# Kernel tuning notes

Measured on AMD Instinct MI355X. Metric: run time of the kernel, lower is better.

## Reference

```python
import math
import jax
import jax.numpy as jnp
from jax import lax

D_MODEL = 1024
BATCH = 8
SEQ = 4096
DEPTH = 4

GRID_W = 64
CTX_LEN = 256
N_MIXERS = 2
HEAD_DIM = 64
RWKV_HEADS = D_MODEL // HEAD_DIM
DECAY_LORA = 64
AAA_LORA = 64
MV_LORA = 32
GATE_LORA = 160
N_MIX_COEF = 6
DIFF_HEADS = D_MODEL // (2 * HEAD_DIM)
D_FF = 4 * D_MODEL
Q_BLOCK = 128
ROPE_THETA = 10000.0
ROPE_PAIRS = HEAD_DIM // 4
NORM_EPS = 1e-6
SUBLN_EPS = 1e-5
GN_EPS = 64e-5
N_RWKV = (DEPTH + 1) // 2
N_DIFF = DEPTH // 2
N_VRES = N_RWKV - 1


def _rmsnorm(x, g, eps=NORM_EPS):
    xf = x.astype(jnp.float32)
    y = xf * lax.rsqrt(jnp.mean(jnp.square(xf), axis=-1, keepdims=True) + eps)
    return (y * g).astype(x.dtype)


def _modulate(h, shift, scale):
    return h * (1 + scale) + shift


def _sqrelu_mlp(h, w1, w2):
    return jnp.square(jax.nn.relu(h @ w1)) @ w2


def _rope_tables(L):
    rows = L // GRID_W
    row = jnp.repeat(jnp.arange(rows, dtype=jnp.int32), GRID_W)
    col = jnp.tile(jnp.arange(GRID_W, dtype=jnp.int32), rows)
    inv = ROPE_THETA ** (-jnp.arange(ROPE_PAIRS, dtype=jnp.float32) / ROPE_PAIRS)
    ang_r = row.astype(jnp.float32)[:, None] * inv[None, :]
    ang_c = col.astype(jnp.float32)[:, None] * inv[None, :]
    return (jnp.cos(ang_r), jnp.sin(ang_r), jnp.cos(ang_c), jnp.sin(ang_c))


def _rope_half(x, cos, sin):
    x1, x2 = jnp.split(x, 2, axis=-1)
    return jnp.concatenate([x1 * cos - x2 * sin, x1 * sin + x2 * cos], axis=-1)


def _rope2d(x, rope):
    cos_r, sin_r, cos_c, sin_c = rope
    xr, xc = jnp.split(x, 2, axis=-1)
    return jnp.concatenate([_rope_half(xr, cos_r, sin_r), _rope_half(xc, cos_c, sin_c)], axis=-1).astype(x.dtype)


def _token_shift(h):
    z = jnp.zeros_like(h[:, :1])
    prev = jnp.concatenate([z, h[:, :-1]], axis=1)
    nxt = jnp.concatenate([h[:, 1:], z], axis=1)
    return 0.5 * (prev + nxt) - h


def _rwkv_features(h, mix, w_rkv, w0, w1, w2, a0, a1, a2, g1, g2, k_k, k_a, vres):
    B, T, _ = h.shape
    xx = _token_shift(h)
    xr, xw, xk, xv, xa, xg = (h + xx * mix[m] for m in range(N_MIX_COEF))
    r, k, v = jnp.einsum('sbtd,sde->sbte', jnp.stack([xr, xk, xv]), w_rkv)
    decays = tuple(
        jnp.exp(-jnp.exp(-jax.nn.softplus(-(w0[d] + jnp.tanh(xw @ w1[d]) @ w2[d]).astype(jnp.float32)) - 0.5))
        for d in range(2))
    gates = tuple(jax.nn.sigmoid(xg @ g1[d]) @ g2[d] for d in range(2))
    a = jax.nn.sigmoid(a0 + (xa @ a1) @ a2)
    if vres is not None:
        v_first, v0, v1, v2 = vres
        v = v + (v_first - v) * jax.nn.sigmoid(v0 + (xv @ v1) @ v2)
    kk = (k * k_k).reshape(B, T, RWKV_HEADS, HEAD_DIM)
    inv_norm = lax.rsqrt(jnp.maximum(jnp.sum(jnp.square(kk.astype(jnp.float32)), -1, keepdims=True), 1e-24))
    kk = (kk * inv_norm.astype(kk.dtype)).reshape(B, T, D_MODEL)
    k = k * (1 + (a - 1) * k_a)
    return (r, k, v, kk, a, decays, gates)


def _wkv_scan(r, decay, k, v, a_vec, b_vec, s0, reverse):
    B, T, _ = r.shape

    def to_steps(t):
        return jnp.moveaxis(t.astype(jnp.float32).reshape(B, T, RWKV_HEADS, HEAD_DIM), 1, 0)

    def step(S, inp):
        r_t, w_t, k_t, v_t, a_t, b_t = inp
        sa = jnp.einsum('bhvk,bhk->bhv', S, a_t)
        S = S * w_t[:, :, None, :] + sa[..., None] * b_t[:, :, None, :] + v_t[..., None] * k_t[:, :, None, :]
        return S, jnp.einsum('bhvk,bhk->bhv', S, r_t)

    s_fin, o = lax.scan(step, s0, tuple(to_steps(t) for t in (r, decay, k, v, a_vec, b_vec)), reverse=reverse)
    return s_fin, jnp.moveaxis(o, 0, 1).reshape(B, T, D_MODEL)


def _group_norm(o, g, b):
    B, T, _ = o.shape
    oh = o.astype(jnp.float32).reshape(B, T, RWKV_HEADS, HEAD_DIM)
    mu = jnp.mean(oh, axis=-1, keepdims=True)
    var = jnp.mean(jnp.square(oh - mu), axis=-1, keepdims=True)
    on = ((oh - mu) * lax.rsqrt(var + GN_EPS)).reshape(B, T, D_MODEL)
    return on * g + b


def _rwkv_output(f, o_f, o_b, r_k, ln_g, ln_b, w_o):
    r, k, v, _, _, _, gates = f
    B, T, _ = r.shape
    hs = (B, T, RWKV_HEADS, HEAD_DIM)
    bonus = (jnp.sum((r * k).reshape(hs) * r_k, axis=-1, keepdims=True) * v.reshape(hs)).reshape(B, T, D_MODEL)
    y_f = (_group_norm(o_f, ln_g, ln_b).astype(r.dtype) + bonus) * gates[0]
    y_b = (_group_norm(o_b, ln_g, ln_b).astype(r.dtype) + bonus) * gates[1]
    return (y_f + y_b) @ w_o


def _scan_dir(f, d, s_init, reverse):
    r, k, v, kk, a, decays, _ = f
    return _wkv_scan(r, decays[d], k, v, -kk, kk * a, s_init, reverse)


def _rwkv_mixer(h_lat, h_ctx, feat_params, out_params, vres_lat, vres_ctx, need_ctx_out):
    f_ctx = _rwkv_features(h_ctx, *feat_params, vres_ctx)
    f_lat = _rwkv_features(h_lat, *feat_params, vres_lat)
    s0 = jnp.zeros((h_lat.shape[0], RWKV_HEADS, HEAD_DIM, HEAD_DIM), jnp.float32)
    s_cf, o_cf = _scan_dir(f_ctx, 0, s0, False)
    _, o_lf = _scan_dir(f_lat, 0, s_cf, False)
    s_cb, o_cb = _scan_dir(f_ctx, 1, s0, True)
    _, o_lb = _scan_dir(f_lat, 1, s_cb, True)
    y_lat = _rwkv_output(f_lat, o_lf.astype(h_lat.dtype), o_lb.astype(h_lat.dtype), *out_params)
    y_ctx = _rwkv_output(f_ctx, o_cf.astype(h_ctx.dtype), o_cb.astype(h_ctx.dtype), *out_params) if need_ctx_out else None
    return y_lat, y_ctx, f_lat[2], f_ctx[2]


def _diff_attention(h_lat, h_ctx, w_qkv, w_o, lq1, lk1, lq2, lk2, subln_g, lambda_init, rope, need_ctx_out):
    B, L, _ = h_lat.shape

    def project(h):
        T = h.shape[1]
        q, k, v = jnp.split(h @ w_qkv, 3, axis=-1)
        q = q.reshape(B, T, DIFF_HEADS, 2, HEAD_DIM).transpose(0, 2, 3, 1, 4)
        k = k.reshape(B, T, DIFF_HEADS, 2, HEAD_DIM).transpose(0, 2, 3, 1, 4)
        v = v.reshape(B, T, DIFF_HEADS, 2 * HEAD_DIM).transpose(0, 2, 1, 3)
        return q, k, v

    q_l, k_l, v_l = project(h_lat)
    _, k_c, v_c = project(h_ctx) if not need_ctx_out else (None, None, None)
    if need_ctx_out:
        q_c, k_c, v_c = project(h_ctx)
    q_l = _rope2d(q_l, rope)
    k_l = _rope2d(k_l, rope)
    lam = (jnp.exp(jnp.sum(lq1 * lk1).astype(jnp.float32)) - jnp.exp(jnp.sum(lq2 * lk2).astype(jnp.float32))
           + lambda_init)
    scale = HEAD_DIM ** -0.5

    def combine(s):
        p = jax.nn.softmax(s.astype(jnp.float32) * scale, axis=-1)
        return p[:, :, 0] - lam * p[:, :, 1]

    def head_out(o):
        T = o.shape[1]
        o = _rmsnorm(o, subln_g, SUBLN_EPS) * (1 - lambda_init)
        return o.reshape(B, T, D_MODEL) @ w_o

    k_all = jnp.concatenate([k_l, k_c], axis=3)
    v_all = jnp.concatenate([v_l, v_c], axis=2)
    nb = L // Q_BLOCK
    q_blocks = q_l.reshape(B, DIFF_HEADS, 2, nb, Q_BLOCK, HEAD_DIM).transpose(3, 0, 1, 2, 4, 5)

    def block(qb):
        a = combine(jnp.einsum('bhsqd,bhskd->bhsqk', qb, k_all))
        return jnp.einsum('bhqk,bhkv->bhqv', a.astype(v_all.dtype), v_all)

    o_l = lax.map(block, q_blocks)
    o_l = o_l.transpose(1, 0, 3, 2, 4).reshape(B, L, DIFF_HEADS, 2 * HEAD_DIM)
    y_lat = head_out(o_l)
    y_ctx = None
    if need_ctx_out:
        a_c = combine(jnp.einsum('bhsqd,bhskd->bhsqk', q_c, k_c))
        o_c = jnp.einsum('bhqk,bhkv->bhqv', a_c.astype(v_c.dtype), v_c).transpose(0, 2, 1, 3)
        y_ctx = head_out(o_c)
    return y_lat, y_ctx


def setup_inputs(seed: int = 0) -> dict:
    key = jax.random.key(seed)
    ks = iter(jax.random.split(key, 48))
    D = D_MODEL

    def nrm(shape, s):
        return jax.random.normal(next(ks), shape, jnp.float32) * s

    def uni(shape, lo, hi):
        return jax.random.uniform(next(ks), shape, jnp.float32, lo, hi)

    return {
        'x': nrm((BATCH, SEQ, D), 1.0),
        'c': nrm((BATCH, D), 1.0),
        'ctx': nrm((BATCH, CTX_LEN, D), 1.0),
        'c_ctx': nrm((D,), 1.0),
        'ada_w': nrm((DEPTH, D, 6 * D), 0.5 * D ** -0.5),
        'ada_b': nrm((DEPTH, 6 * D), 0.01),
        'norm_g': 1.0 + nrm((DEPTH, 2, D), 0.02),
        'final_g': 1.0 + nrm((D,), 0.02),
        'rw_mix': uni((N_RWKV, N_MIX_COEF, D), 0.0, 1.0),
        'rw_w_rkv': nrm((N_RWKV, 3, D, D), D ** -0.5),
        'rw_w0': uni((N_RWKV, 2, D), -6.0, -1.0),
        'rw_w1': nrm((N_RWKV, 2, D, DECAY_LORA), D ** -0.5),
        'rw_w2': nrm((N_RWKV, 2, DECAY_LORA, D), 0.1 * DECAY_LORA ** -0.5),
        'rw_a0': nrm((N_RWKV, D), 0.1),
        'rw_a1': nrm((N_RWKV, D, AAA_LORA), D ** -0.5),
        'rw_a2': nrm((N_RWKV, AAA_LORA, D), 0.1 * AAA_LORA ** -0.5),
        'rw_g1': nrm((N_RWKV, 2, D, GATE_LORA), D ** -0.5),
        'rw_g2': nrm((N_RWKV, 2, GATE_LORA, D), GATE_LORA ** -0.5),
        'rw_kk': 0.85 + nrm((N_RWKV, D), 0.02),
        'rw_ka': 1.0 + nrm((N_RWKV, D), 0.02),
        'rw_rk': nrm((N_RWKV, RWKV_HEADS, HEAD_DIM), 0.1),
        'rw_ln_g': 1.0 + nrm((N_RWKV, D), 0.02),
        'rw_ln_b': nrm((N_RWKV, D), 0.01),
        'rw_w_o': nrm((N_RWKV, D, D), D ** -0.5),
        'rw_v0': 1.0 + nrm((N_VRES, D), 0.02),
        'rw_v1': nrm((N_VRES, D, MV_LORA), D ** -0.5),
        'rw_v2': nrm((N_VRES, MV_LORA, D), 0.1 * MV_LORA ** -0.5),
        'da_w_qkv': nrm((N_DIFF, D, 3 * D), D ** -0.5),
        'da_w_o': nrm((N_DIFF, D, D), D ** -0.5),
        'da_lq1': nrm((N_DIFF, HEAD_DIM), 0.1),
        'da_lk1': nrm((N_DIFF, HEAD_DIM), 0.1),
        'da_lq2': nrm((N_DIFF, HEAD_DIM), 0.1),
        'da_lk2': nrm((N_DIFF, HEAD_DIM), 0.1),
        'da_subln_g': 1.0 + nrm((N_DIFF, 2 * HEAD_DIM), 0.02),
        'mlp_w1': nrm((DEPTH, D, D_FF), D ** -0.5),
        'mlp_w2': nrm((DEPTH, D_FF, D), D_FF ** -0.5),
    }


def reference(x, c, ctx, c_ctx, ada_w, ada_b, norm_g, final_g,
              rw_mix, rw_w_rkv, rw_w0, rw_w1, rw_w2, rw_a0, rw_a1, rw_a2,
              rw_g1, rw_g2, rw_kk, rw_ka, rw_rk, rw_ln_g, rw_ln_b, rw_w_o,
              rw_v0, rw_v1, rw_v2,
              da_w_qkv, da_w_o, da_lq1, da_lk1, da_lq2, da_lk2, da_subln_g,
              mlp_w1, mlp_w2):
    L = x.shape[1]
    rope = _rope_tables(L)
    xc = ctx
    v_first_lat = None
    v_first_ctx = None
    for i in range(DEPTH):
        last = i == DEPTH - 1
        mod_lat = (jax.nn.silu(c) @ ada_w[i] + ada_b[i])[:, None, :]
        mod_ctx = jax.nn.silu(c_ctx) @ ada_w[i] + ada_b[i]
# ... rest of the reference not shown
```

## Files before the change

### kernel.hip

```cpp
#include <hip/hip_runtime.h>
#include <hip/hip_cooperative_groups.h>
#include <cstdio>
namespace cg = cooperative_groups;

#define DI __device__ __forceinline__
typedef unsigned short bf16_t;
using bf16x8 = __attribute__((ext_vector_type(8))) short;
using f32x16 = __attribute__((ext_vector_type(16))) float;
typedef __bf16 bfv2 __attribute__((ext_vector_type(2)));
typedef float fv2 __attribute__((ext_vector_type(2)));
#define MFMA32(a, b, c) __builtin_amdgcn_mfma_f32_32x32x16_bf16((a), (b), (c), 0, 0, 0)

constexpr int D = 1024, NB = 8, SL = 4096, CL = 256;
constexpr int NLAT = NB * SL, NCTX = NB * CL, NTOK = NLAT + NCTX;
constexpr int HROWS = NTOK / 2;
constexpr int TK = SL + CL;
constexpr size_t MiB = 1048576;
constexpr size_t OFF_W2 = 476 * MiB;
constexpr size_t OFF_W = 0, OFF_XC = 36 * MiB, OFF_MODS = 44 * MiB, OFF_MISC = 45 * MiB, OFF_VF = 46 * MiB, OFF_TR = 114 * MiB;
constexpr size_t W_RKV = 0;
constexpr size_t W_L1 = W_RKV + 3072ull * 2048;
constexpr size_t W_W2 = W_L1 + 640ull * 2048;
constexpr size_t W_A2 = W_W2 + 2ull * 65536;
constexpr size_t W_G2 = W_A2 + 65536;
constexpr size_t W_V2 = W_G2 + 2ull * 196608;
constexpr size_t W_WO = W_V2 + 65536;
constexpr size_t W_M1 = W_WO + 1048576;
constexpr size_t W_M2 = W_M1 + 4194304;
constexpr size_t W_QKV = 0;
constexpr size_t HALF_ARR = (size_t)HROWS * 1024 * 2;
constexpr size_t TR_HX = 0;
constexpr size_t TR_T1 = 2 * HALF_ARR;
constexpr size_t TR_R = TR_T1 + (size_t)HROWS * 640 * 2;
constexpr size_t TR_K = TR_R + HALF_ARR, TR_V = TR_K + HALF_ARR, TR_A = TR_V + HALF_ARR;
constexpr size_t TR_WL0 = TR_A + HALF_ARR, TR_WL1 = TR_WL0 + HALF_ARR, TR_G0 = TR_WL1 + HALF_ARR, TR_G1 = TR_G0 + HALF_ARR;
constexpr size_t FULL_ARR = (size_t)NTOK * 1024 * 2;
constexpr size_t TR_H = 0, TR_Q = FULL_ARR, TR_KK = 2 * FULL_ARR, TR_VT = 3 * FULL_ARR;
constexpr size_t TR_H2 = 0, TR_HID = FULL_ARR;

struct P {
  const float *x, *c, *ctx, *c_ctx, *ada_w, *ada_b, *norm_g, *final_g;
  const float *rw_mix, *rw_w_rkv, *rw_w0, *rw_w1, *rw_w2, *rw_a0, *rw_a1, *rw_a2, *rw_g1, *rw_g2, *rw_kk, *rw_ka, *rw_rk, *rw_ln_g, *rw_ln_b, *rw_w_o, *rw_v0, *rw_v1, *rw_v2;
  const float *da_w_qkv, *da_w_o, *da_lq1, *da_lk1, *da_lq2, *da_lk2, *da_subln_g, *mlp_w1, *mlp_w2;
  float* out;
  char* ws;
  int only;
  int pad;
};

DI float bf2f(bf16_t h) { return __uint_as_float(((unsigned)h) << 16); }
DI unsigned pack2(float a, float b) { fv2 v = {a, b}; bfv2 r = __builtin_convertvector(v, bfv2); return __builtin_bit_cast(unsigned, r); }
DI bf16_t f2bf(float a) { return (bf16_t)(pack2(a, 0.f) & 0xffffu); }
DI float lo_bf(unsigned u) { return __uint_as_float(u << 16); }
DI float hi_bf(unsigned u) { return __uint_as_float(u & 0xffff0000u); }
DI float sigmoidf_(float x) { return 1.f / (1.f + __expf(-x)); }
DI float wave_sum(float v) {
#pragma unroll
  for (int o = 32; o > 0; o >>= 1) v += __shfl_xor(v, o);
  return v;
}
template <int N> DI float ror_add(float x) { return x + __builtin_bit_cast(float, __builtin_amdgcn_mov_dpp(__builtin_bit_cast(int, x), 0x120 + N, 0xf, 0xf, true)); }
DI float rowsum16(float x) { x = ror_add<8>(x); x = ror_add<4>(x); x = ror_add<2>(x); x = ror_add<1>(x); return x; }

DI int opaque_tid() { int t = threadIdx.x; asm volatile("" : "+v"(t)); return t; }
DI float* resid_row(const P& p, int gr) { return gr < NLAT ? p.out + (size_t)gr * D : (float*)(p.ws + OFF_XC) + (size_t)(gr - NLAT) * D; }
DI int mod_row(int gr) { return gr < NLAT ? gr / SL : 8; }
DI const float* mods_ptr(const P& p, int layer, int mrow) { return (const float*)(p.ws + OFF_MODS) + ((size_t)layer * 9 + mrow) * 6144; }
DI int half_gtile(int hf, int lt) { return lt < 128 ? hf * 128 + lt : 256 + hf * 8 + (lt - 128); }
DI int first_tile(int base) { int g = gridDim.x; int s = (int)blockIdx.x - (base % g); if (s < 0) s += g; return s; }
DI size_t w_off(int layer) { return (layer & 1) ? OFF_W2 : OFF_W; }
DI float lambda_init(int layer) { return 0.8f - 0.6f * expf(-0.3f * (float)layer); }

DI void phase_init(const P& p, char* smem) {
  const int tidx = opaque_tid();
  const int tid = tidx;
  float* sc = (float*)smem;
  float* mods = (float*)(p.ws + OFF_MODS);
  for (int item = blockIdx.x; item < 96; item += gridDim.x) {
    const int layer = item / 24, cb = item % 24;
    __syncthreads();
    for (int i = tid; i < 9 * 1024; i += 256) {
      int r = i >> 10, k = i & 1023;
      float v = r < 8 ? p.c[r * 1024 + k] : p.c_ctx[k];
      sc[i] = v / (1.f + expf(-v));
    }
    __syncthreads();
    const int w = tid >> 6, q = tid & 63;
    float4 acc[9];
#pragma unroll
    for (int r = 0; r < 9; r++) acc[r] = make_float4(0.f, 0.f, 0.f, 0.f);
    const float* wp = p.ada_w + (size_t)layer * 1024 * 6144 + cb * 256 + q * 4;
    for (int k = w * 256; k < w * 256 + 256; k++) {
      float4 wv = *(const float4*)(wp + (size_t)k * 6144);
#pragma unroll
      for (int r = 0; r < 9; r++) {
        float s = sc[r * 1024 + k];
        acc[r].x += s * wv.x; acc[r].y += s * wv.y; acc[r].z += s * wv.z; acc[r].w += s * wv.w;
      }
    }
    __syncthreads();
    float4* red = (float4*)smem;
#pragma unroll
    for (int r = 0; r < 9; r++) red[(w * 9 + r) * 64 + q] = acc[r];
    __syncthreads();
    for (int i = tid; i < 9 * 64; i += 256) {
      int r = i / 64, qq = i % 64;
      float4 s0 = red[(0 * 9 + r) * 64 + qq], s1 = red[(1 * 9 + r) * 64 + qq], s2 = red[(2 * 9 + r) * 64 + qq], s3 = red[(3 * 9 + r) * 64 + qq];
      float4 bb = *(const float4*)(p.ada_b + layer * 6144 + cb * 256 + qq * 4);
      float4 o = make_float4(s0.x + s1.x + s2.x + s3.x + bb.x, s0.y + s1.y + s2.y + s3.y + bb.y, s0.z + s1.z + s2.z + s3.z + bb.z, s0.w + s1.w + s2.w + s3.w + bb.w);
      *(float4*)(mods + ((size_t)layer * 9 + r) * 6144 + cb * 256 + qq * 4) = o;
    }
  }
  if (blockIdx.x == gridDim.x - 1) {
    float* misc = (float*)(p.ws + OFF_MISC);
    for (int i = tid; i < 1024; i += 256) {
      int pos = i / 16, f = i % 16;
      float inv = powf(10000.f, -(float)f / 16.f);
      float ang = (float)pos * inv;
      misc[i] = cosf(ang);
      misc[1024 + i] = sinf(ang);
    }
    misc[4096 + tid] = 0.f;
    if (tid < 2) {
      float s1 = 0.f, s2 = 0.f;
      for (int k = 0; k < 64; k++) { s1 += p.da_lq1[tid * 64 + k] * p.da_lk1[tid * 64 + k]; s2 += p.da_lq2[tid * 64 + k] * p.da_lk2[tid * 64 + k]; }
      misc[2048 + tid] = expf(s1) - expf(s2) + lambda_init(2 * tid + 1);
    }
  }
  const size_t n4 = (size_t)NLAT * D / 4, c4 = (size_t)NCTX * D / 4;
  const float4* xs = (const float4*)p.x; float4* xo = (float4*)p.out;
  for (size_t i = (size_t)blockIdx.x * 256 + tid; i < n4; i += (size_t)gridDim.x * 256) xo[i] = xs[i];
  const float4* cs = (const float4*)p.ctx; float4* co = (float4*)(p.ws + OFF_XC);
  for (size_t i = (size_t)blockIdx.x * 256 + tid; i < c4; i += (size_t)gridDim.x * 256) co[i] = cs[i];
}

DI void conv_mat(const float* __restrict__ src, int K, int N, bf16_t* __restrict__ dst, int ldd, int koff, const float* __restrict__ scale,
                 int Kp, int Np, float* sm, int& base, int vb, int vg) {
  const int tidx = opaque_tid();
  const int tid = tidx;
  const int tk = Kp / 64, tn = Np / 64, nt = tk * tn;
  int t0_ = vb - (base % vg);
  if (t0_ < 0) t0_ += vg;
  for (int t = t0_; t < nt; t += vg) {
    const int k0 = (t / tn) * 64, n0 = (t % tn) * 64;
    __syncthreads();
#pragma unroll
    for (int i = 0; i < 4; i++) {
      int kr = (tid >> 4) + 16 * i, nc = (tid & 15) * 4;
      float4 v = make_float4(0.f, 0.f, 0.f, 0.f);
      if (src != nullptr && k0 + kr < K && n0 + nc < N) {
        v = *(const float4*)(src + (size_t)(k0 + kr) * N + n0 + nc);
        if (scale) { float s = scale[k0 + kr]; v.x *= s; v.y *= s; v.z *= s; v.w *= s; }
      }
      sm[kr * 65 + nc + 0] = v.x; sm[kr * 65 + nc + 1] = v.y; sm[kr * 65 + nc + 2] = v.z; sm[kr * 65 + nc + 3] = v.w;
    }
    __syncthreads();
    const int n = tid >> 2, kb = (tid & 3) * 16;
    unsigned o[8];
#pragma unroll
    for (int i = 0; i < 8; i++) o[i] = pack2(sm[(kb + 2 * i) * 65 + n], sm[(kb + 2 * i + 1) * 65 + n]);
    uint4* dp = (uint4*)(dst + (size_t)(n0 + n) * ldd + koff + k0 + kb);
    dp[0] = make_uint4(o[0], o[1], o[2], o[3]);
    dp[1] = make_uint4(o[4], o[5], o[6], o[7]);
  }
  base += nt;
}

DI void phase_conv(const P& p, int layer, char* smem, int vb, int vg) {
  if (vb < 0) return;
  float* sm = (float*)smem;
  bf16_t* W = (bf16_t*)(p.ws + w_off(layer));
  int base = 0;
  const int j = layer / 2;
  if ((layer & 1) == 0) {
    for (int s = 0; s < 3; s++) {
      const float* src = p.rw_w_rkv + ((size_t)j * 3 + s) * 1048576;
      conv_mat(src, 1024, 1024, W + W_RKV + (size_t)s * 1024 * 2048, 2048, 0, nullptr, 1024, 1024, sm, base, vb, vg);
    }
    for (int pass = 0; pass < 2; pass++) {
      const int ko = pass * 1024;
      const float* m1 = pass ? p.rw_mix + ((size_t)j * 6 + 1) * 1024 : nullptr;
      const float* m4 = pass ? p.rw_mix + ((size_t)j * 6 + 4) * 1024 : nullptr;
      const float* m5 = pass ? p.rw_mix + ((size_t)j * 6 + 5) * 1024 : nullptr;
      const float* m3 = pass ? p.rw_mix + ((size_t)j * 6 + 3) * 1024 : nullptr;
      bf16_t* L1 = W + W_L1;
      conv_mat(p.rw_w1 + ((size_t)j * 2 + 0) * 65536, 1024, 64, L1 + 0ull * 2048, 2048, ko, m1, 1024, 64, sm, base, vb, vg);
      conv_mat(p.rw_w1 + ((size_t)j * 2 + 1) * 65536, 1024, 64, L1 + 64ull * 2048, 2048, ko, m1, 1024, 64, sm, base, vb, vg);
      conv_mat(p.rw_a1 + (size_t)j * 65536, 1024, 64, L1 + 128ull * 2048, 2048, ko, m4, 1024, 64, sm, base, vb, vg);
      conv_mat(p.rw_g1 + ((size_t)j * 2 + 0) * 163840, 1024, 160, L1 + 256ull * 2048, 2048, ko, m5, 1024, 192, sm, base, vb, vg);
      conv_mat(p.rw_g1 + ((size_t)j * 2 + 1) * 163840, 1024, 160, L1 + 448ull * 2048, 2048, ko, m5, 1024, 192, sm, base, vb, vg);
      conv_mat(j > 0 ? p.rw_v1 + (size_t)(j - 1) * 32768 : nullptr, 1024, 32, L1 + 192ull * 2048, 2048, ko, m3, 1024, 64, sm, base, vb, vg);
    }
    conv_mat(p.rw_w2 + ((size_t)j * 2 + 0) * 65536, 64, 1024, W + W_W2, 64, 0, nullptr, 64, 1024, sm, base, vb, vg);
    conv_mat(p.rw_w2 + ((size_t)j * 2 + 1) * 65536, 64, 1024, W + W_W2 + 65536, 64, 0, nullptr, 64, 1024, sm, base, vb, vg);
    conv_mat(p.rw_a2 + (size_t)j * 65536, 64, 1024, W + W_A2, 64, 0, nullptr, 64, 1024, sm, base, vb, vg);
    conv_mat(p.rw_g2 + ((size_t)j * 2 + 0) * 163840, 160, 1024, W + W_G2, 192, 0, nullptr, 192, 1024, sm, base, vb, vg);
    conv_mat(p.rw_g2 + ((size_t)j * 2 + 1) * 163840, 160, 1024, W + W_G2 + 196608, 192, 0, nullptr, 192, 1024, sm, base, vb, vg);
    conv_mat(j > 0 ? p.rw_v2 + (size_t)(j - 1) * 32768 : nullptr, 32, 1024, W + W_V2, 64, 0, nullptr, 64, 1024, sm, base, vb, vg);
    conv_mat(p.rw_w_o + (size_t)j * 1048576, 1024, 1024, W + W_WO, 1024, 0, nullptr, 1024, 1024, sm, base, vb, vg);
  } else {
    conv_mat(p.da_w_qkv + (size_t)j * 3145728, 1024, 3072, W + W_QKV, 1024, 0, nullptr, 1024, 3072, sm, base, vb, vg);
    conv_mat(p.da_w_o + (size_t)j * 1048576, 1024, 1024, W + W_WO, 1024, 0, nullptr, 1024, 1024, sm, base, vb, vg);
  }
  conv_mat(p.mlp_w1 + (size_t)layer * 4194304, 1024, 4096, W + W_M1, 1024, 0, nullptr, 1024, 4096, sm, base, vb, vg);
  conv_mat(p.mlp_w2 + (size_t)layer * 4194304, 4096, 1024, W + W_M2, 4096, 0, nullptr, 4096, 1024, sm, base, vb, vg);
}

DI void phase_prep(const P& p, int layer, int sub, int hf, bool shift, bf16_t* H, int ldh, bool skip_ctx) {
  const int tidx = opaque_tid();
  const int lane = tidx & 63, wv = tidx >> 6;
  const int nrows = hf < 0 ? (skip_ctx ? NLAT : NTOK) : HROWS;
  const int nseg = nrows / 8;
  const float* ng = p.norm_g + ((size_t)layer * 2 + sub) * 1024;
  for (int seg = blockIdx.x * 4 + wv; seg < nseg; seg += gridDim.x * 4) {
    const int lr0 = seg * 8;
    const int gr0 = hf < 0 ? lr0 : (lr0 < 16384 ? hf * 16384 + lr0 : NLAT + hf * 1024 + (lr0 - 16384));
    const bool lat = gr0 < NLAT;
    const int T = lat ? SL : CL;
    const int t0 = lat ? (gr0 % SL) : ((gr0 - NLAT) % CL);
    const float* xbase = resid_row(p, gr0);
    const float* md = mods_ptr(p, layer, mod_row(gr0));
    float4 g4[4], sc4[4], sh4[4];
#pragma unroll
    for (int jx = 0; jx < 4; jx++) {
      int ch = jx * 256 + lane * 4;
      g4[jx] = *(const float4*)(ng + ch);
      sh4[jx] = *(const float4*)(md + sub * 3072 + ch);
      sc4[jx] = *(const float4*)(md + sub * 3072 + 1024 + ch);
      g4[jx].x *= (1.f + sc4[jx].x); g4[jx].y *= (1.f + sc4[jx].y); g4[jx].z *= (1.f + sc4[jx].z); g4[jx].w *= (1.f + sc4[jx].w);
    }
    float4 hp[4], hc[4], hn[4];
    const int tb = shift ? -1 : 0, te = shift ? 9 : 8;
    for (int tt = tb; tt < te; tt++) {
      const int t = t0 + tt;
      if (t >= 0 && t < T) {
        const float* xr = xbase + (ptrdiff_t)tt * D;
        float ss = 0.f;
#pragma unroll
        for (int jx = 0; jx < 4; jx++) {
          hn[jx] = *(const float4*)(xr + jx * 256 + lane * 4);
          ss += hn[jx].x * hn[jx].x + hn[jx].y * hn[jx].y + hn[jx].z * hn[jx].z + hn[jx].w * hn[jx].w;
        }
        ss = wave_sum(ss);
        const float rs = rsqrtf(ss * (1.f / 1024.f) + 1e-6f);
#pragma unroll
        for (int jx = 0; jx < 4; jx++) {
          hn[jx].x = hn[jx].x * rs * g4[jx].x + sh4[jx].x; hn[jx].y = hn[jx].y * rs * g4[jx].y + sh4[jx].y;
          hn[jx].z = hn[jx].z * rs * g4[jx].z + sh4[jx].z; hn[jx].w = hn[jx].w * rs * g4[jx].w + sh4[jx].w;
        }
      } else {
#pragma unroll
        for (int jx = 0; jx < 4; jx++) hn[jx] = make_float4(0.f, 0.f, 0.f, 0.f);
      }
      if (!shift) {
        bf16_t* hr = H + (size_t)(lr0 + tt) * ldh;
#pragma unroll
        for (int jx = 0; jx < 4; jx++) *(uint2*)(hr + jx * 256 + lane * 4) = make_uint2(pack2(hn[jx].x, hn[jx].y), pack2(hn[jx].z, hn[jx].w));
      } else if (tt >= 1) {
        bf16_t* hr = H + (size_t)(lr0 + tt - 1) * ldh;
#pragma unroll
        for (int jx = 0; jx < 4; jx++) {
          *(uint2*)(hr + jx * 256 + lane * 4) = make_uint2(pack2(hc[jx].x, hc[jx].y), pack2(hc[jx].z, hc[jx].w));
          float4 xx;
          xx.x = 0.5f * (hp[jx].x + hn[jx].x) - hc[jx].x; xx.y = 0.5f * (hp[jx].y + hn[jx].y) - hc[jx].y;
          xx.z = 0.5f * (hp[jx].z + hn[jx].z) - hc[jx].z; xx.w = 0.5f * (hp[jx].w + hn[jx].w) - hc[jx].w;
          *(uint2*)(hr + 1024 + jx * 256 + lane * 4) = make_uint2(pack2(xx.x, xx.y), pack2(xx.z, xx.w));
        }
      }
#pragma unroll
      for (int jx = 0; jx < 4; jx++) { hp[jx] = hc[jx]; hc[jx] = hn[jx]; }
    }
  }
}
// ... 118 lines not shown
    __builtin_amdgcn_sched_barrier(0);
    __builtin_amdgcn_s_setprio(1);
    const bf16_t* a_s = sA + cur * 128 * LDT + aoff;
    const bf16_t* b_s = sB + cur * 128 * LDT + boff;
#pragma unroll
    for (int kk = 0; kk < 4; kk++) {
      bf16x8 af[2], bq[2];
#pragma unroll
      for (int mi = 0; mi < 2; mi++) af[mi] = *(const bf16x8*)(a_s + mi * 32 * LDT + kk * 16);
#pragma unroll
      for (int ni = 0; ni < 2; ni++) bq[ni] = *(const bf16x8*)(b_s + ni * 32 * LDT + kk * 16);
#pragma unroll
      for (int mi = 0; mi < 2; mi++)
#pragma unroll
        for (int ni = 0; ni < 2; ni++) acc[mi][ni] = MFMA32(af[mi], bq[ni], acc[mi][ni]);
    }
    __builtin_amdgcn_s_setprio(0);
    __builtin_amdgcn_sched_barrier(0);
    if (kt + 1 < 16) GM_STORE(cur ^ 1);
    __syncthreads();
  }
}

constexpr int EST = 132;
DI void acc_to_lds(const f32x16 (&acc)[2][2], float* es) {
  const int tidx = opaque_tid();
  const int lane = tidx & 63, w = tidx >> 6, wm = w >> 1, wn = w & 1;
#pragma unroll
  for (int mi = 0; mi < 2; mi++)
#pragma unroll
    for (int ni = 0; ni < 2; ni++)
#pragma unroll
      for (int r = 0; r < 16; r++)
        es[(wm * 64 + mi * 32 + (r & 3) + 8 * (r >> 2) + 4 * (lane >> 5)) * EST + wn * 64 + ni * 32 + (lane & 31)] = acc[mi][ni][r];
}
#define EPI8_BEGIN                                                                   \
  {                                                                                  \
    float* es = (float*)smem;                                                        \
    acc_to_lds(acc, es);                                                             \
    __syncthreads();                                                                 \
    for (int pass = 0; pass < 8; pass++) {                                           \
      const int row = pass * 16 + (tidx >> 4), col = (tidx & 15) * 8;  \
      const float4 e_va = *(const float4*)(es + row * EST + col);                    \
      const float4 e_vb = *(const float4*)(es + row * EST + col + 4);                \
      float v[8] = {e_va.x, e_va.y, e_va.z, e_va.w, e_vb.x, e_vb.y, e_vb.z, e_vb.w};
#define EPI8_END                                                                     \
    }                                                                                \
    __syncthreads();                                                                 \
  }
DI uint4 pack8(const float (&v)[8]) { return make_uint4(pack2(v[0], v[1]), pack2(v[2], v[3]), pack2(v[4], v[5]), pack2(v[6], v[7])); }
DI void unpack8(const uint4 u, float (&v)[8]) {
  v[0] = lo_bf(u.x); v[1] = hi_bf(u.x); v[2] = lo_bf(u.y); v[3] = hi_bf(u.y); v[4] = lo_bf(u.z); v[5] = hi_bf(u.z); v[6] = lo_bf(u.w); v[7] = hi_bf(u.w);
}
DI void resid_update(float* xp, const float* gate, const float (&v)[8]) {
  float4 x0 = *(const float4*)xp, x1 = *(const float4*)(xp + 4);
  const float4 g0 = *(const float4*)gate, g1 = *(const float4*)(gate + 4);
  x0.x += g0.x * v[0]; x0.y += g0.y * v[1]; x0.z += g0.z * v[2]; x0.w += g0.w * v[3];
  x1.x += g1.x * v[4]; x1.y += g1.y * v[5]; x1.z += g1.z * v[6]; x1.w += g1.w * v[7];
  *(float4*)xp = x0; *(float4*)(xp + 4) = x1;
}

DI bool xcd_tile(int t, int Mt, int Nt, int& mt, int& nt) {
  const int G = gridDim.x, spx = G >> 3, tn = spx >> 3;
  const int r = t % G, round = t / G;
  const int xcd = r & 7, li = r >> 3;
  const int smn = Mt >> 3, snn = Nt / tn;
  const int st = round * 8 + xcd;
  if (st >= smn * snn) return false;
  const int smi = st % smn, sni = st / smn;
  mt = smi * 8 + (li & 7);
  nt = sni * tn + (li >> 3);
  return true;
}
DI int xcd_rounds(int Mt, int Nt) { const int tn = gridDim.x >> 6; return ((Mt >> 3) * (Nt / tn) + 7) >> 3; }

DI void phase_t1(const P& p, int layer, char* smem) {
  const int j = layer / 2;
  const int tidx = opaque_tid();
  const bf16_t* HX = (const bf16_t*)(p.ws + OFF_TR + TR_HX);
  const bf16_t* WL1 = (const bf16_t*)(p.ws + w_off(0)) + W_L1;
  bf16_t* T1 = (bf16_t*)(p.ws + OFF_TR + TR_T1);
  for (int t = blockIdx.x; t < 136 * 5; t += gridDim.x) {
    const int nt = t % 5, lt = t / 5;
    f32x16 acc[2][2];
    if (nt == 1) gemm_mainloop(HX + (size_t)lt * 128 * 2048, 2048, WL1 + (size_t)nt * 128 * 2048, 2048, 2048, smem, acc);
    else gemm_mainloop_mix(HX + (size_t)lt * 128 * 2048, p.rw_mix + ((size_t)j * 6 + (nt == 0 ? 1 : 5)) * 1024, WL1 + (size_t)nt * 128 * 2048, 2048, smem, acc);
    EPI8_BEGIN
      const int c = nt * 128 + col;
      if (c < 128) {
#pragma unroll
        for (int e = 0; e < 8; e++) v[e] = tanhf(v[e]);
      } else if (c >= 256) {
#pragma unroll
        for (int e = 0; e < 8; e++) v[e] = sigmoidf_(v[e]);
      }
      *(uint4*)(T1 + (size_t)(lt * 128 + row) * 640 + c) = pack8(v);
    EPI8_END
  }
}

DI void phase_feat(const P& p, int layer, int hf, char* smem) {
  const int tidx = opaque_tid();
  const int j = layer / 2;
  const bf16_t* W = (const bf16_t*)(p.ws + w_off(layer));
  const bf16_t* HX = (const bf16_t*)(p.ws + OFF_TR + TR_HX);
  const bf16_t* T1 = (const bf16_t*)(p.ws + OFF_TR + TR_T1);
  bf16_t* VF = (bf16_t*)(p.ws + OFF_VF);
  for (int t = blockIdx.x; t < xcd_rounds(136, 24) * (int)gridDim.x; t += gridDim.x) {
// ... 219 lines not shown
    const uint4 ua = *(const uint4*)(Aa + off), uv = *(const uint4*)(V + off), ug0 = *(const uint4*)(G0 + off), ug1 = *(const uint4*)(G1 + off);
    const unsigned aof[4] = {uof.x, uof.y, uof.z, uof.w}, aob[4] = {uob.x, uob.y, uob.z, uob.w}, ar[4] = {ur.x, ur.y, ur.z, ur.w}, ak[4] = {uk.x, uk.y, uk.z, uk.w};
    const unsigned aa[4] = {ua.x, ua.y, ua.z, ua.w}, av[4] = {uv.x, uv.y, uv.z, uv.w}, ag0[4] = {ug0.x, ug0.y, ug0.z, ug0.w}, ag1[4] = {ug1.x, ug1.y, ug1.z, ug1.w};
    const float* ka = p.rw_ka + (size_t)j * 1024 + c0;
    const float* rk = p.rw_rk + (size_t)j * 1024 + c0;
    const float* lg = p.rw_ln_g + (size_t)j * 1024 + c0;
    const float* lb = p.rw_ln_b + (size_t)j * 1024 + c0;
    float of[8], obv[8];
    float sf = 0.f, sf2 = 0.f, sb = 0.f, sb2 = 0.f, br = 0.f;
#pragma unroll
    for (int e = 0; e < 8; e++) {
      const int w = e >> 1;
      of[e] = (e & 1) ? hi_bf(aof[w]) : lo_bf(aof[w]);
      obv[e] = (e & 1) ? hi_bf(aob[w]) : lo_bf(aob[w]);
      const float r = (e & 1) ? hi_bf(ar[w]) : lo_bf(ar[w]);
      const float k = (e & 1) ? hi_bf(ak[w]) : lo_bf(ak[w]);
      const float a = (e & 1) ? hi_bf(aa[w]) : lo_bf(aa[w]);
      sf += of[e]; sf2 += of[e] * of[e]; sb += obv[e]; sb2 += obv[e] * obv[e];
      br += r * k * (1.f + (a - 1.f) * ka[e]) * rk[e];
    }
#pragma unroll
    for (int o = 1; o < 8; o <<= 1) { sf += __shfl_xor(sf, o); sf2 += __shfl_xor(sf2, o); sb += __shfl_xor(sb, o); sb2 += __shfl_xor(sb2, o); br += __shfl_xor(br, o); }
    const float muf = sf * (1.f / 64.f), mub = sb * (1.f / 64.f);
    const float rsf = rsqrtf(fmaxf(sf2 * (1.f / 64.f) - muf * muf, 0.f) + 64e-5f);
    const float rsb = rsqrtf(fmaxf(sb2 * (1.f / 64.f) - mub * mub, 0.f) + 64e-5f);
    float y[8];
#pragma unroll
    for (int e = 0; e < 8; e++) {
      const int w = e >> 1;
      const float v = (e & 1) ? hi_bf(av[w]) : lo_bf(av[w]);
      const float g0 = (e & 1) ? hi_bf(ag0[w]) : lo_bf(ag0[w]);
      const float g1 = (e & 1) ? hi_bf(ag1[w]) : lo_bf(ag1[w]);
      const float bonus = br * v;
      y[e] = ((of[e] - muf) * rsf * lg[e] + lb[e] + bonus) * g0 + ((obv[e] - mub) * rsb * lg[e] + lb[e] + bonus) * g1;
    }
    *(uint4*)(G0 + off) = make_uint4(pack2(y[0], y[1]), pack2(y[2], y[3]), pack2(y[4], y[5]), pack2(y[6], y[7]));
  }
}

DI void phase_rw_out(const P& p, int layer, int hf, char* smem) {
  const int tidx = opaque_tid();
  const bf16_t* Y = (const bf16_t*)(p.ws + OFF_TR + TR_G0);
  const bf16_t* WO = (const bf16_t*)(p.ws + w_off(layer)) + W_WO;
  const int nlt = (layer == 3) ? 128 : 136;
  for (int t = blockIdx.x; t < xcd_rounds(nlt, 8) * (int)gridDim.x; t += gridDim.x) {
    int lt, nt_;
    if (!xcd_tile(t, nlt, 8, lt, nt_)) continue;
    const int n0 = nt_ * 128;
    const int gt = half_gtile(hf, lt);
    f32x16 acc[2][2];
    gemm_mainloop(Y + (size_t)lt * 128 * 1024, 1024, WO + (size_t)n0 * 1024, 1024, 1024, smem, acc);
    const float* gate = mods_ptr(p, layer, mod_row(gt * 128)) + 2048 + n0;
    float* xr = resid_row(p, gt * 128) + n0;
    EPI8_BEGIN
      resid_update(xr + (size_t)row * D + col, gate + col, v);
    EPI8_END
  }
}

DI void phase_mlp1(const P& p, int layer, char* smem) {
  const int tidx = opaque_tid();
  const bf16_t* H2 = (const bf16_t*)(p.ws + OFF_TR + TR_H2);
  const bf16_t* W1 = (const bf16_t*)(p.ws + w_off(layer)) + W_M1;
  bf16_t* HID = (bf16_t*)(p.ws + OFF_TR + TR_HID);
  const int nmt = (layer == 3) ? 256 : 272;
  const int ngrp = nmt / 16;
  (void)ngrp;
  for (int t = blockIdx.x; t < xcd_rounds(nmt, 32) * (int)gridDim.x; t += gridDim.x) {
    int gt, nt;
    if (!xcd_tile(t, nmt, 32, gt, nt)) continue;
    f32x16 acc[2][2];
    gemm_mainloop(H2 + (size_t)gt * 128 * 1024, 1024, W1 + (size_t)nt * 128 * 1024, 1024, 1024, smem, acc);
    EPI8_BEGIN
#pragma unroll
      for (int e = 0; e < 8; e++) { const float rl = fmaxf(v[e], 0.f); v[e] = rl * rl; }
      *(uint4*)(HID + (size_t)(gt * 128 + row) * 4096 + nt * 128 + col) = pack8(v);
    EPI8_END
  }
}
DI void phase_mlp2(const P& p, int layer, char* smem) {
  const int tidx = opaque_tid();
  const bf16_t* HID = (const bf16_t*)(p.ws + OFF_TR + TR_HID);
  const bf16_t* W2 = (const bf16_t*)(p.ws + w_off(layer)) + W_M2;
  const int nmt = (layer == 3) ? 256 : 272;
  for (int t = blockIdx.x; t < xcd_rounds(nmt, 8) * (int)gridDim.x; t += gridDim.x) {
    int gt, nt_;
    if (!xcd_tile(t, nmt, 8, gt, nt_)) continue;
    const int n0 = nt_ * 128;
    f32x16 acc[2][2];
    gemm_mainloop(HID + (size_t)gt * 128 * 4096, 4096, W2 + (size_t)n0 * 4096, 4096, 4096, smem, acc);
    const float* gate = mods_ptr(p, layer, mod_row(gt * 128)) + 5120 + n0;
    float* xr = resid_row(p, gt * 128) + n0;
    EPI8_BEGIN
      resid_update(xr + (size_t)row * D + col, gate + col, v);
    EPI8_END
  }
}

DI void phase_qkv(const P& p, int layer, char* smem) {
  const int tidx = opaque_tid();
  const bf16_t* H = (const bf16_t*)(p.ws + OFF_TR + TR_H);
  const bf16_t* WQ = (const bf16_t*)(p.ws + w_off(layer)) + W_QKV;
  bf16_t* Q = (bf16_t*)(p.ws + OFF_TR + TR_Q);
  bf16_t* Kb = (bf16_t*)(p.ws + OFF_TR + TR_KK);
  bf16_t* VT = (bf16_t*)(p.ws + OFF_TR + TR_VT);
  const float* cosT = (const float*)(p.ws + OFF_MISC);
  const float* sinT = cosT + 1024;
  for (int t = blockIdx.x; t < xcd_rounds(272, 24) * (int)gridDim.x; t += gridDim.x) {
    int gt, nt;
    if (!xcd_tile(t, 272, 24, gt, nt)) continue;
    f32x16 acc[2][2];
    gemm_mainloop(H + (size_t)gt * 128 * 1024, 1024, WQ + (size_t)nt * 128 * 1024, 1024, 1024, smem, acc);
    const bool lat = gt < 256;
    const int b = lat ? gt / 32 : (gt - 256) / 2;
    const int t0 = lat ? (gt % 32) * 128 : (gt - 256) % 2 * 128;
    const int tq0 = lat ? t0 : SL + t0;
    const int typ = nt / 8, h = nt % 8;
    if (typ < 2) {
      bf16_t* dst = typ == 0 ? Q : Kb;
      const float qs = typ == 0 ? 0.125f * 1.44269504088896f : 1.f;
      float kmx = 0.f;
      EPI8_BEGIN
        const int sidx = col >> 6, d0 = col & 63;
        if (lat) {
          const float4 pa = *(const float4*)(es + row * EST + (col ^ 16));
          const float4 pb = *(const float4*)(es + row * EST + (col ^ 16) + 4);
          const float pr[8] = {pa.x, pa.y, pa.z, pa.w, pb.x, pb.y, pb.z, pb.w};
          const int tt = t0 + row;
          const int pos = (d0 < 32) ? (tt >> 6) : (tt & 63);
          const float4 ca = *(const float4*)(cosT + pos * 16 + (d0 & 8)), cb = *(const float4*)(cosT + pos * 16 + (d0 & 8) + 4);
          const float4 sa = *(const float4*)(sinT + pos * 16 + (d0 & 8)), sb = *(const float4*)(sinT + pos * 16 + (d0 & 8) + 4);
          const float cs[8] = {ca.x, ca.y, ca.z, ca.w, cb.x, cb.y, cb.z, cb.w};
          const float sn[8] = {sa.x, sa.y, sa.z, sa.w, sb.x, sb.y, sb.z, sb.w};
          const float sgn = (d0 & 16) ? 1.f : -1.f;
#pragma unroll
          for (int e = 0; e < 8; e++) v[e] = v[e] * cs[e] + sgn * pr[e] * sn[e];
        }
#pragma unroll
        for (int e = 0; e < 8; e++) v[e] *= qs;
        const uint4 pk_ = pack8(v);
        *(uint4*)(dst + ((size_t)((b * 8 + h) * 2 + sidx) * TK + tq0 + row) * 64 + d0) = pk_;
        if (typ == 1) {
          float rv_[8];
          unpack8(pk_, rv_);
          float ssq_ = 0.f;
#pragma unroll
          for (int e = 0; e < 8; e++) ssq_ += rv_[e] * rv_[e];
// ... 86 lines not shown
      for (int db = 0; db < 4; db++)
#pragma unroll
        for (int r = 0; r < 16; r++) o[db][r] = 0.f;
      float l = 0.f;
      uint4 rk0, rk1, rv0, rv1, rv2, rv3;
      const unsigned kvo = (unsigned)((tid >> 3) * 64 + (tid & 7) * 8);
      const unsigned vvo = (unsigned)((tid >> 3) * TK + (tid & 7) * 8);
      const unsigned sko = (unsigned)((tid >> 3) * LDT + (tid & 7) * 8);
      const unsigned svo = (unsigned)((tid >> 3) * LDV + (tid & 7) * 8);
#define ISSUE_KV(kt_)                                                             \
      {                                                                           \
        const bf16_t* kb_ = Kp0 + (size_t)(kbeg + (kt_) * 64) * 64;               \
        const bf16_t* vb_ = Vp0 + (kbeg + (kt_) * 64);                            \
        unsigned kvo_ = kvo, vvo_ = vvo;                                          \
        asm volatile("" : "+v"(kvo_), "+v"(vvo_));     \
        rk0 = *(const uint4*)(kb_ + kvo_);                                        \
        rk1 = *(const uint4*)(kb_ + (kvo_ + 32u * 64u));                          \
        rv0 = *(const uint4*)(vb_ + vvo_);                                        \
        rv1 = *(const uint4*)(vb_ + (vvo_ + 32u * (unsigned)TK));                 \
        rv2 = *(const uint4*)(vb_ + (vvo_ + 64u * (unsigned)TK));                 \
        rv3 = *(const uint4*)(vb_ + (vvo_ + 96u * (unsigned)TK));                 \
      }
#define ST_V(ptr_, r_) { *(uint2*)(ptr_) = make_uint2(r_.x, r_.y); *(uint2*)((ptr_) + 4) = make_uint2(r_.z, r_.w); }
#define STAGE_KV(buf_)                                                            \
      {                                                                           \
        bf16_t* ks_ = sK + (buf_) * 64 * LDT + sko;                               \
        bf16_t* vs_ = sV + (buf_) * 128 * LDV + svo;                              \
        *(uint4*)(ks_) = rk0;                                                     \
        *(uint4*)(ks_ + 32 * LDT) = rk1;                                          \
        ST_V(vs_, rv0); ST_V(vs_ + 32 * LDV, rv1); ST_V(vs_ + 64 * LDV, rv2); ST_V(vs_ + 96 * LDV, rv3); \
      }
      __syncthreads();
      ISSUE_KV(0);
      STAGE_KV(0);
      __syncthreads();
      for (int kt = 0; kt < ntiles; kt++) {
        const int buf = kt & 1;
        const bool more = kt + 1 < ntiles;
        if (more) ISSUE_KV(kt + 1);
        __builtin_amdgcn_sched_barrier(0);
        const bf16_t* kS = sK + buf * 64 * LDT;
        const bf16_t* vS = sV + buf * 128 * LDV;
#pragma unroll
        for (int kb = 0; kb < 2; kb++) {
          bf16x8 kf[4];
#pragma unroll
          for (int kk = 0; kk < 4; kk++) kf[kk] = *(const bf16x8*)(kS + (kb * 32 + l31) * LDT + kk * 16 + g * 8);
          __builtin_amdgcn_sched_barrier(0);
          f32x16 st;
#pragma unroll
          for (int r = 0; r < 16; r++) st[r] = nmq;
#pragma unroll
          for (int kk = 0; kk < 4; kk++) st = MFMA32(kf[kk], qf[kk], st);
          float ls = 0.f;
          bf16x8 pk[2];
#pragma unroll
          for (int hh = 0; hh < 2; hh++) {
            float e[8];
#pragma unroll
            for (int i = 0; i < 8; i++) { e[i] = __builtin_amdgcn_exp2f(st[hh * 8 + i]); ls += e[i]; }
            const uint4 u = make_uint4(pack2(e[0], e[1]), pack2(e[2], e[3]), pack2(e[4], e[5]), pack2(e[6], e[7]));
            pk[hh] = __builtin_bit_cast(bf16x8, u);
          }
          l += ls;
#pragma unroll
          for (int hh = 0; hh < 2; hh++) {
            uint4 vf[4];
#pragma unroll
            for (int db = 0; db < 4; db++) {
              const bf16_t* vp = vS + (db * 32 + l31) * LDV + kb * 32 + hh * 16 + 4 * g;
              const uint2 lo = *(const uint2*)vp;
              const uint2 hi = *(const uint2*)(vp + 8);
              vf[db] = make_uint4(lo.x, lo.y, hi.x, hi.y);
            }
            __builtin_amdgcn_sched_barrier(0);
#pragma unroll
            for (int db = 0; db < 4; db++) o[db] = MFMA32(__builtin_bit_cast(bf16x8, vf[db]), pk[hh], o[db]);
          }
        }
        __builtin_amdgcn_sched_barrier(0);
        if (more) STAGE_KV(buf ^ 1);
        __syncthreads();
      }
      const float lt = l + __shfl_xor(l, 32);
      if (s == 0) {
        const float inv = 1.f / lt;
#pragma unroll
        for (int db = 0; db < 4; db++)
#pragma unroll
          for (int rq = 0; rq < 4; rq++) {
            const int d = db * 32 + 8 * rq + 4 * g;
            *(uint2*)(op + d) = make_uint2(packh2(o[db][4 * rq] * inv, o[db][4 * rq + 1] * inv), packh2(o[db][4 * rq + 2] * inv, o[db][4 * rq + 3] * inv));
          }
      } else {
        const float inv = lam / lt;
        float ssq = 0.f;
#pragma unroll
        for (int db = 0; db < 4; db++)
#pragma unroll
          for (int rq = 0; rq < 4; rq++) {
            const int d = db * 32 + 8 * rq + 4 * g;
            const uint2 u0 = *(const uint2*)(op + d);
            const float a0 = lo_h(u0.x) - o[db][4 * rq] * inv, a1 = hi_h(u0.x) - o[db][4 * rq + 1] * inv;
            const float a2 = lo_h(u0.y) - o[db][4 * rq + 2] * inv, a3 = hi_h(u0.y) - o[db][4 * rq + 3] * inv;
            o[db][4 * rq] = a0; o[db][4 * rq + 1] = a1; o[db][4 * rq + 2] = a2; o[db][4 * rq + 3] = a3;
            ssq += a0 * a0 + a1 * a1 + a2 * a2 + a3 * a3;
          }
        ssq += __shfl_xor(ssq, 32);
        const float rs = rsqrtf(ssq * (1.f / 128.f) + 1e-5f) * oml;
#pragma unroll
        for (int db = 0; db < 4; db++)
#pragma unroll
          for (int rq = 0; rq < 4; rq++) {
            const int d = db * 32 + 8 * rq + 4 * g;
            const float4 sg = *(const float4*)(subg + d);
            *(uint2*)(op + d) = make_uint2(pack2(o[db][4 * rq] * rs * sg.x, o[db][4 * rq + 1] * rs * sg.y),
                                           pack2(o[db][4 * rq + 2] * rs * sg.z, o[db][4 * rq + 3] * rs * sg.w));
          }
      }
    }
  }
}

DI void phase_at_out(const P& p, int layer, char* smem) {
  const int tidx = opaque_tid();
  const bf16_t* O = (const bf16_t*)(p.ws + OFF_TR + TR_H);
  const bf16_t* WO = (const bf16_t*)(p.ws + w_off(layer)) + W_WO;
  const int nmt = (layer == 3) ? 256 : 272;
  for (int t = blockIdx.x; t < xcd_rounds(nmt, 8) * (int)gridDim.x; t += gridDim.x) {
    int gt, nt_;
    if (!xcd_tile(t, nmt, 8, gt, nt_)) continue;
    const int n0 = nt_ * 128;
    f32x16 acc[2][2];
    gemm_mainloop(O + (size_t)gt * 128 * 1024, 1024, WO + (size_t)n0 * 1024, 1024, 1024, smem, acc);
    const float* gate = mods_ptr(p, layer, mod_row(gt * 128)) + 2048 + n0;
    float* xr = resid_row(p, gt * 128) + n0;
    EPI8_BEGIN
      resid_update(xr + (size_t)row * D + col, gate + col, v);
    EPI8_END
  }
}

DI void phase_final(const P& p) {
  const int tidx = opaque_tid();
  const int lane = tidx & 63, wv = tidx >> 6;
  for (int row = blockIdx.x * 4 + wv; row < NLAT; row += gridDim.x * 4) {
    float* xr = p.out + (size_t)row * D;
    float4 v[4];
    float ss = 0.f;
#pragma unroll
    for (int jx = 0; jx < 4; jx++) { v[jx] = *(const float4*)(xr + jx * 256 + lane * 4); ss += v[jx].x * v[jx].x + v[jx].y * v[jx].y + v[jx].z * v[jx].z + v[jx].w * v[jx].w; }
    ss = wave_sum(ss);
    const float rs = rsqrtf(ss * (1.f / 1024.f) + 1e-6f);
#pragma unroll
    for (int jx = 0; jx < 4; jx++) {
      const float4 g = *(const float4*)(p.final_g + jx * 256 + lane * 4);
      *(float4*)(xr + jx * 256 + lane * 4) = make_float4(v[jx].x * rs * g.x, v[jx].y * rs * g.y, v[jx].z * rs * g.z, v[jx].w * rs * g.w);
    }
  }
}

#define XB_TMO      128
#define XB_XCNT(j)  (256  + 64 * (j))
#define XB_XSUB(j)  (1280 + 64 * (j))
#define XB_XGEN(j)  (2304 + 64 * (j))
#define XB_TOP      3328
#define XB_TOPGEN   3392
#define XCD_BAR_WORDS 3456
#define XB_SPIN_CAP (1u << 22)
#define LAS __attribute__((address_space(3)))
DI unsigned xb_ld(unsigned* p) { return __hip_atomic_load(p, __ATOMIC_RELAXED, __HIP_MEMORY_SCOPE_AGENT); }
DI unsigned xb_add(unsigned* p, unsigned v) { return __hip_atomic_fetch_add(p, v, __ATOMIC_RELAXED, __HIP_MEMORY_SCOPE_AGENT); }
DI unsigned xb_xcc_id() { return (unsigned)__builtin_amdgcn_s_getreg((3 << 11) | 20) & 0xFu; }
#define XB_SPIN(cond, bar) do { unsigned _sp = 0; while (cond) { __builtin_amdgcn_s_sleep(1); \
    if ((++_sp & 255u) == 0u) { if (xb_ld(&(bar)[XB_TMO])) break; if (_sp > XB_SPIN_CAP) { atomicAdd(&(bar)[XB_TMO], 1u); break; } } } } while (0)
struct XcdBarrier { unsigned* bar; unsigned x; volatile LAS unsigned* st; };
DI XcdBarrier xcd_barrier_post(unsigned* bar, volatile LAS unsigned* st) {
  XcdBarrier b; b.bar = bar; b.x = xb_xcc_id(); b.st = st;
  if (threadIdx.x == 0) (void)xb_add(&bar[XB_XCNT(b.x)], 1u);
  return b;
}
DI void xcd_barrier_complete(unsigned* bar, unsigned x, unsigned& nloc, unsigned& nx) {
  const unsigned G = gridDim.x * gridDim.y * gridDim.z;
  unsigned sum, cnt, mine, sp = 0u;
  for (;;) {
    sum = 0u; cnt = 0u; mine = 0u;
#pragma unroll
    for (unsigned j = 0; j < 16; ++j) { const unsigned c = xb_ld(&bar[XB_XCNT(j)]); sum += c; cnt += (c > 0u) ? 1u : 0u; mine = (j == x) ? c : mine; }
    if (sum == G) break;
    __builtin_amdgcn_s_sleep(1);
    if ((++sp & 255u) == 0u) { if (xb_ld(&bar[XB_TMO])) break; if (sp > XB_SPIN_CAP) { atomicAdd(&bar[XB_TMO], 1u); break; } }
// ... 165 lines not shown
```

Baseline: 12.54 ms.

## Drop initial residual copy by reading inputs directly; hoist V loads in attention

The init phase no longer copies x and ctx into the residual buffers. The layer-0 prep reads the input tensors directly, and the layer-0 mixer output epilogue reads the residual from the inputs and writes it to the output and ctx buffers. This removes a full-size fp32 copy of about 140 MB of traffic. Separately, in the attention inner loop the first V fragment loads are issued before the exp/pack work and the second before the PV MFMAs, so LDS latency can overlap with ALU work at the cost of more live registers.

```diff
diff --git a/kernel.hip b/kernel.hip
--- a/kernel.hip
+++ b/kernel.hip
@@ -64,6 +64,7 @@
 
 DI int opaque_tid() { int t = threadIdx.x; asm volatile("" : "+v"(t)); return t; }
 DI float* resid_row(const P& p, int gr) { return gr < NLAT ? p.out + (size_t)gr * D : (float*)(p.ws + OFF_XC) + (size_t)(gr - NLAT) * D; }
+DI const float* input_row(const P& p, int gr) { return gr < NLAT ? p.x + (size_t)gr * D : p.ctx + (size_t)(gr - NLAT) * D; }
 DI int mod_row(int gr) { return gr < NLAT ? gr / SL : 8; }
 DI const float* mods_ptr(const P& p, int layer, int mrow) { return (const float*)(p.ws + OFF_MODS) + ((size_t)layer * 9 + mrow) * 6144; }
 DI int half_gtile(int hf, int lt) { return lt < 128 ? hf * 128 + lt : 256 + hf * 8 + (lt - 128); }
@@ -127,11 +128,6 @@
       misc[2048 + tid] = expf(s1) - expf(s2) + lambda_init(2 * tid + 1);
     }
   }
-  const size_t n4 = (size_t)NLAT * D / 4, c4 = (size_t)NCTX * D / 4;
-  const float4* xs = (const float4*)p.x; float4* xo = (float4*)p.out;
-  for (size_t i = (size_t)blockIdx.x * 256 + tid; i < n4; i += (size_t)gridDim.x * 256) xo[i] = xs[i];
-  const float4* cs = (const float4*)p.ctx; float4* co = (float4*)(p.ws + OFF_XC);
-  for (size_t i = (size_t)blockIdx.x * 256 + tid; i < c4; i += (size_t)gridDim.x * 256) co[i] = cs[i];
 }
 
 DI void conv_mat(const float* __restrict__ src, int K, int N, bf16_t* __restrict__ dst, int ldd, int koff, const float* __restrict__ scale,
@@ -218,7 +214,7 @@
     const bool lat = gr0 < NLAT;
     const int T = lat ? SL : CL;
     const int t0 = lat ? (gr0 % SL) : ((gr0 - NLAT) % CL);
-    const float* xbase = resid_row(p, gr0);
+    const float* xbase = (layer == 0 && sub == 0) ? input_row(p, gr0) : resid_row(p, gr0);
     const float* md = mods_ptr(p, layer, mod_row(gr0));
     float4 g4[4], sc4[4], sh4[4];
 #pragma unroll
@@ -443,8 +439,8 @@
 DI void unpack8(const uint4 u, float (&v)[8]) {
   v[0] = lo_bf(u.x); v[1] = hi_bf(u.x); v[2] = lo_bf(u.y); v[3] = hi_bf(u.y); v[4] = lo_bf(u.z); v[5] = hi_bf(u.z); v[6] = lo_bf(u.w); v[7] = hi_bf(u.w);
 }
-DI void resid_update(float* xp, const float* gate, const float (&v)[8]) {
-  float4 x0 = *(const float4*)xp, x1 = *(const float4*)(xp + 4);
+DI void resid_update(float* xp, const float* xsrc, const float* gate, const float (&v)[8]) {
+  float4 x0 = *(const float4*)xsrc, x1 = *(const float4*)(xsrc + 4);
   const float4 g0 = *(const float4*)gate, g1 = *(const float4*)(gate + 4);
   x0.x += g0.x * v[0]; x0.y += g0.y * v[1]; x0.z += g0.z * v[2]; x0.w += g0.w * v[3];
   x1.x += g1.x * v[4]; x1.y += g1.y * v[5]; x1.z += g1.z * v[6]; x1.w += g1.w * v[7];
@@ -770,8 +766,9 @@
     gemm_mainloop(Y + (size_t)lt * 128 * 1024, 1024, WO + (size_t)n0 * 1024, 1024, 1024, smem, acc);
     const float* gate = mods_ptr(p, layer, mod_row(gt * 128)) + 2048 + n0;
     float* xr = resid_row(p, gt * 128) + n0;
+    const float* xs = layer == 0 ? input_row(p, gt * 128) + n0 : xr;
     EPI8_BEGIN
-      resid_update(xr + (size_t)row * D + col, gate + col, v);
+      resid_update(xr + (size_t)row * D + col, xs + (size_t)row * D + col, gate + col, v);
     EPI8_END
   }
 }
@@ -810,7 +807,7 @@
     const float* gate = mods_ptr(p, layer, mod_row(gt * 128)) + 5120 + n0;
     float* xr = resid_row(p, gt * 128) + n0;
     EPI8_BEGIN
-      resid_update(xr + (size_t)row * D + col, gate + col, v);
+      resid_update(xr + (size_t)row * D + col, xr + (size_t)row * D + col, gate + col, v);
     EPI8_END
   }
 }
@@ -1003,6 +1000,15 @@
           for (int r = 0; r < 16; r++) st[r] = nmq;
 #pragma unroll
           for (int kk = 0; kk < 4; kk++) st = MFMA32(kf[kk], qf[kk], st);
+          uint4 vf0[4];
+#pragma unroll
+          for (int db = 0; db < 4; db++) {
+            const bf16_t* vp = vS + (db * 32 + l31) * LDV + kb * 32 + 4 * g;
+            const uint2 lo = *(const uint2*)vp;
+            const uint2 hi = *(const uint2*)(vp + 8);
+            vf0[db] = make_uint4(lo.x, lo.y, hi.x, hi.y);
+          }
+          __builtin_amdgcn_sched_barrier(0);
           float ls = 0.f;
           bf16x8 pk[2];
 #pragma unroll
@@ -1014,20 +1020,19 @@
             pk[hh] = __builtin_bit_cast(bf16x8, u);
           }
           l += ls;
-#pragma unroll
-          for (int hh = 0; hh < 2; hh++) {
-            uint4 vf[4];
-#pragma unroll
-            for (int db = 0; db < 4; db++) {
-              const bf16_t* vp = vS + (db * 32 + l31) * LDV + kb * 32 + hh * 16 + 4 * g;
-              const uint2 lo = *(const uint2*)vp;
-              const uint2 hi = *(const uint2*)(vp + 8);
-              vf[db] = make_uint4(lo.x, lo.y, hi.x, hi.y);
-            }
-            __builtin_amdgcn_sched_barrier(0);
-#pragma unroll
-            for (int db = 0; db < 4; db++) o[db] = MFMA32(__builtin_bit_cast(bf16x8, vf[db]), pk[hh], o[db]);
+          uint4 vf1[4];
+#pragma unroll
+          for (int db = 0; db < 4; db++) {
+            const bf16_t* vp = vS + (db * 32 + l31) * LDV + kb * 32 + 16 + 4 * g;
+            const uint2 lo = *(const uint2*)vp;
+            const uint2 hi = *(const uint2*)(vp + 8);
+            vf1[db] = make_uint4(lo.x, lo.y, hi.x, hi.y);
           }
+          __builtin_amdgcn_sched_barrier(0);
+#pragma unroll
+          for (int db = 0; db < 4; db++) o[db] = MFMA32(__builtin_bit_cast(bf16x8, vf0[db]), pk[0], o[db]);
+#pragma unroll
+          for (int db = 0; db < 4; db++) o[db] = MFMA32(__builtin_bit_cast(bf16x8, vf1[db]), pk[1], o[db]);
         }
         __builtin_amdgcn_sched_barrier(0);
         if (more) STAGE_KV(buf ^ 1);
@@ -1087,7 +1092,7 @@
     const float* gate = mods_ptr(p, layer, mod_row(gt * 128)) + 2048 + n0;
     float* xr = resid_row(p, gt * 128) + n0;
     EPI8_BEGIN
-      resid_update(xr + (size_t)row * D + col, gate + col, v);
+      resid_update(xr + (size_t)row * D + col, xr + (size_t)row * D + col, gate + col, v);
     EPI8_END
   }
 }
```

Measured after the change: 12.49 ms. No clear change (-0.4%).
